# Kernel tuning notes

Hardware: AMD Instinct MI355X
Metric: run time of the kernel (lower is better)

## Reference

```python
import jax, jax.numpy as jnp
from jax import lax
import numpy as np

D_MODEL = 2048
BATCH = 4
SEQ = 8192
DEPTH = 1
DEC_BATCH = 8
DEC_SEQ = 64
PAST_LEN = 2048

CHUNK = 64
EPS = 1e-6
M_EXPAND = 2
M_D_INNER = M_EXPAND * D_MODEL
M_HEAD_DIM = 64
M_N_HEADS = M_D_INNER // M_HEAD_DIM
M_N_GROUPS = 8
M_D_STATE = 128
M_D_CONV = 4
M_CONV_DIM = M_D_INNER + 2 * M_N_GROUPS * M_D_STATE
F_N_HEADS = 16
F_HEAD_DIM = 128
F_WIDTH = F_N_HEADS * F_HEAD_DIM
Q_BLOCK = 128
D_FF = 5504
FFN_CONV = 3
N_MOD = 6
IN_SIZES = (M_D_INNER, M_CONV_DIM, M_N_HEADS, F_WIDTH, F_WIDTH, F_WIDTH, F_N_HEADS, D_MODEL, D_MODEL)
IN_COLS = M_D_INNER + M_CONV_DIM + M_N_HEADS + 3 * F_WIDTH + F_N_HEADS + 2 * D_MODEL


def _rms(x):
    xf = x.astype(jnp.float32)
    return (xf * lax.rsqrt(jnp.mean(xf * xf, axis=-1, keepdims=True) + EPS)).astype(x.dtype)


def _split_cols(t, sizes):
    outs, off = [], 0
    for s in sizes:
        outs.append(t[..., off:off + s])
        off += s
    return outs


def _causal_dwconv(u, buf, w, b):
    width = w.shape[0]
    L = u.shape[1]
    up = jnp.concatenate([buf.astype(u.dtype), u], axis=1)
    y = b
    for j in range(width):
        y = y + up[:, j:j + L] * w[j]
    return y, up[:, L:]


def _ssd(x, dt, a, bm, cm, h0):
    bsz, L, H, P = x.shape
    G, N = bm.shape[2], bm.shape[3]
    Hg = H // G
    Q = min(CHUNK, L)
    nc = L // Q

    def to_chunks(t):
        return jnp.moveaxis(t.reshape((bsz, nc, Q) + t.shape[2:]), 1, 0)

    xs = (to_chunks(x.reshape(bsz, L, G, Hg, P)), to_chunks(dt.reshape(bsz, L, G, Hg)),
          to_chunks(bm), to_chunks(cm))
    causal = jnp.tril(jnp.ones((Q, Q), dtype=bool))
    a_g = a.astype(jnp.float32).reshape(G, Hg)

    def step(h, inp):
        xc, dtc, bc, cc = inp
        cum = jnp.cumsum(dtc.astype(jnp.float32) * a_g, axis=1)
        seg = cum[:, :, None] - cum[:, None, :]
        lmat = jnp.exp(jnp.where(causal[None, :, :, None, None], seg, -jnp.inf))
        xdt = xc * dtc[..., None]
        cb = jnp.einsum('bqgn,bsgn->bqsg', cc, bc)
        y = jnp.einsum('bqsg,bqsgh,bsghp->bqghp', cb, lmat, xdt)
        y = y + jnp.einsum('bqgn,bghpn->bqghp', cc, h) * jnp.exp(cum)[..., None]
        decay_end = jnp.exp(cum[:, -1:] - cum)
        h = h * jnp.exp(cum[:, -1])[..., None, None] + jnp.einsum('bsgn,bsgh,bsghp->bghpn', bc, decay_end, xdt)
        return h, y.astype(jnp.float32)

    h, ys = lax.scan(step, h0.astype(jnp.float32).reshape(bsz, G, Hg, P, N), xs)
    y = jnp.moveaxis(ys, 0, 1).reshape(bsz, L, H, P).astype(x.dtype)
    return y, h.reshape(bsz, H, P, N).astype(h0.dtype)


def _fox_attention(q, k, v, cum_q, cum_k, pos_q, pos_k):
    bsz, T, H, Dh = q.shape
    QB = min(Q_BLOCK, T)
    nb = T // QB
    scale = Dh ** -0.5
    ck = jnp.swapaxes(cum_k, 1, 2)

    def blocks(t):
        return jnp.moveaxis(t.reshape((bsz, nb, QB) + t.shape[2:]), 1, 0)

    def one(args):
        qi, cqi, pi = args
        s = jnp.einsum('bqhd,bkhd->bhqk', qi, k).astype(jnp.float32) * scale
        s = s + jnp.swapaxes(cqi, 1, 2)[..., None] - ck[:, :, None, :]
        mask = pos_k[None, :] <= pi[:, None]
        p = jax.nn.softmax(jnp.where(mask, s, -jnp.inf), axis=-1)
        return jnp.einsum('bhqk,bkhd->bqhd', p.astype(v.dtype), v)

    o = lax.map(one, (blocks(q), blocks(cum_q), pos_q.reshape(nb, QB)))
    return jnp.moveaxis(o, 0, 1).reshape(bsz, T, H, Dh)


def _layer(x, c, k_past, v_past, logf_past, ssm_h0, mconv_buf, ffn_buf, p):
    bsz, T, _ = x.shape
    p0 = k_past.shape[1]
    mod = jnp.einsum('bd,de->be', jax.nn.silu(c), p['w_ada']) + p['b_ada']
    sh1, sc1, g1, sh2, sc2, g2 = jnp.split(mod, N_MOD, axis=-1)
    h = _rms(x) * p['norm1_w'] * (1 + sc1[:, None]) + sh1[:, None]
    proj = jnp.einsum('btd,de->bte', h, p['w_in'])
    z, xbc, dt_raw, q, k, v, f_raw, gm_raw, gf_raw = _split_cols(proj, IN_SIZES)

    xbc, new_mconv = _causal_dwconv(xbc, mconv_buf, p['m_conv_w'], p['m_conv_b'])
    xbc = jax.nn.silu(xbc)
    xm, bm, cm = _split_cols(xbc, (M_D_INNER, M_N_GROUPS * M_D_STATE, M_N_GROUPS * M_D_STATE))
    xm = xm.reshape(bsz, T, M_N_HEADS, M_HEAD_DIM)
    dt = jax.nn.softplus(dt_raw + p['m_dt_bias'])
    a = -jnp.exp(p['m_a_log'])
    ym, new_h = _ssd(xm, dt, a, bm.reshape(bsz, T, M_N_GROUPS, M_D_STATE),
                     cm.reshape(bsz, T, M_N_GROUPS, M_D_STATE), ssm_h0)
    ym = (ym + xm * p['m_d'][:, None]).reshape(bsz, T, M_D_INNER) * jax.nn.silu(z)
    ym = _rms(ym.reshape(bsz, T, M_N_GROUPS, M_D_INNER // M_N_GROUPS)).reshape(bsz, T, M_D_INNER) * p['m_norm_w']
    ym = jnp.einsum('bte,ed->btd', ym, p['w_proj_m'])

    q = _rms(q.reshape(bsz, T, F_N_HEADS, F_HEAD_DIM)) * p['q_norm_w']
    k = _rms(k.reshape(bsz, T, F_N_HEADS, F_HEAD_DIM)) * p['k_norm_w']
    v = v.reshape(bsz, T, F_N_HEADS, F_HEAD_DIM)
    logf = jax.nn.log_sigmoid((f_raw + p['f_bias']).astype(jnp.float32))
    k_all = jnp.concatenate([k_past.astype(k.dtype), k], axis=1)
    v_all = jnp.concatenate([v_past.astype(v.dtype), v], axis=1)
    cum_all = jnp.cumsum(jnp.concatenate([logf_past.astype(jnp.float32), logf], axis=1), axis=1)
    pos_k = jnp.arange(p0 + T)
    yf = _fox_attention(q, k_all, v_all, cum_all[:, p0:], cum_all, p0 + jnp.arange(T), pos_k)
    yf = jnp.einsum('bte,ed->btd', yf.reshape(bsz, T, F_WIDTH), p['w_proj_f'])

    mix = jax.nn.sigmoid(gm_raw) * ym + jax.nn.sigmoid(gf_raw) * yf
    x = x + g1[:, None] * jnp.einsum('btd,de->bte', mix, p['w_out'])

    h2 = _rms(x) * p['norm2_w'] * (1 + sc2[:, None]) + sh2[:, None]
    u = jnp.einsum('btd,de->bte', h2, p['w_up'])
    u, new_ffn = _causal_dwconv(u, ffn_buf, p['ffn_conv_w'], p['ffn_conv_b'])
    ua, ub = _split_cols(u, (D_FF, D_FF))
    x = x + g2[:, None] * jnp.einsum('btf,fd->btd', jax.nn.silu(ua) * ub, p['w_down'])
    return x, k, v, logf.astype(x.dtype), new_h, new_mconv, new_ffn


def setup_inputs(seed: int = 0) -> dict:
    key = jax.random.key(seed)
    ks = iter(jax.random.split(key, 40))

    def nrm(shape, s=1.0):
        return s * jax.random.normal(next(ks), shape, jnp.float32)

    def uni(shape, lo, hi):
        return jax.random.uniform(next(ks), shape, jnp.float32, lo, hi)

    dt0 = jnp.exp(uni((DEPTH, M_N_HEADS), np.log(1e-3), np.log(1e-1)))
    return {
        "x_prompt": nrm((BATCH, SEQ, D_MODEL)),
        "x_sample": nrm((DEC_BATCH, DEC_SEQ, D_MODEL)),
        "c_prompt": nrm((BATCH, D_MODEL)),
        "c_sample": nrm((DEC_BATCH, D_MODEL)),
        "cache_fox_k": nrm((DEPTH, DEC_BATCH, PAST_LEN, F_N_HEADS, F_HEAD_DIM)),
        "cache_fox_v": nrm((DEPTH, DEC_BATCH, PAST_LEN, F_N_HEADS, F_HEAD_DIM)),
        "cache_fox_logf": jax.nn.log_sigmoid(2.0 + nrm((DEPTH, DEC_BATCH, PAST_LEN, F_N_HEADS))),
        "state_ssm": nrm((DEPTH, DEC_BATCH, M_N_HEADS, M_HEAD_DIM, M_D_STATE), 0.1),
        "state_mamba_conv": nrm((DEPTH, DEC_BATCH, M_D_CONV - 1, M_CONV_DIM)),
        "state_ffn_conv": nrm((DEPTH, DEC_BATCH, FFN_CONV - 1, 2 * D_FF)),
        "norm1_w": 1.0 + nrm((DEPTH, D_MODEL), 0.02),
        "norm2_w": 1.0 + nrm((DEPTH, D_MODEL), 0.02),
        "w_ada": nrm((DEPTH, D_MODEL, N_MOD * D_MODEL), 0.5 * D_MODEL ** -0.5),
        "b_ada": nrm((DEPTH, N_MOD * D_MODEL), 0.02),
        "w_in": nrm((DEPTH, D_MODEL, IN_COLS), D_MODEL ** -0.5),
        "m_conv_w": nrm((DEPTH, M_D_CONV, M_CONV_DIM), M_D_CONV ** -0.5),
        "m_conv_b": nrm((DEPTH, M_CONV_DIM), 0.02),
        "m_dt_bias": dt0 + jnp.log(-jnp.expm1(-dt0)),
        "m_a_log": jnp.log(uni((DEPTH, M_N_HEADS), 1.0, 16.0)),
        "m_d": 1.0 + nrm((DEPTH, M_N_HEADS), 0.02),
        "m_norm_w": 1.0 + nrm((DEPTH, M_D_INNER), 0.02),
        "f_bias": 2.0 + nrm((DEPTH, F_N_HEADS), 0.1),
        "q_norm_w": 1.0 + nrm((DEPTH, F_HEAD_DIM), 0.02),
        "k_norm_w": 1.0 + nrm((DEPTH, F_HEAD_DIM), 0.02),
        "w_proj_m": nrm((DEPTH, M_D_INNER, D_MODEL), M_D_INNER ** -0.5),
        "w_proj_f": nrm((DEPTH, F_WIDTH, D_MODEL), F_WIDTH ** -0.5),
        "w_out": nrm((DEPTH, D_MODEL, D_MODEL), D_MODEL ** -0.5),
        "w_up": nrm((DEPTH, D_MODEL, 2 * D_FF), D_MODEL ** -0.5),
        "ffn_conv_w": nrm((DEPTH, FFN_CONV, 2 * D_FF), FFN_CONV ** -0.5),
        "ffn_conv_b": nrm((DEPTH, 2 * D_FF), 0.02),
        "w_down": nrm((DEPTH, D_FF, D_MODEL), D_FF ** -0.5),
    }


def reference(x_prompt, x_sample, c_prompt, c_sample, cache_fox_k, cache_fox_v, cache_fox_logf,
              state_ssm, state_mamba_conv, state_ffn_conv, norm1_w, norm2_w, w_ada, b_ada, w_in,
              m_conv_w, m_conv_b, m_dt_bias, m_a_log, m_d, m_norm_w, f_bias, q_norm_w, k_norm_w,
              w_proj_m, w_proj_f, w_out, w_up, ffn_conv_w, ffn_conv_b, w_down):
    bp, dtp = x_prompt.shape[0], x_prompt.dtype
    xp, xs = x_prompt, x_sample
    outs_p = [[] for _ in range(6)]
# ... rest of the reference not shown
```

## Files before the change

kernel.hip:

```cpp
#include <hip/hip_runtime.h>
#include <hip/hip_cooperative_groups.h>
#include <hip/hip_bf16.h>
#include <cstdio>
#include <cstdint>
namespace cg = cooperative_groups;
namespace pg8 {
#define PG8_LAS __attribute__((address_space(3)))
typedef unsigned short bf16_t;
typedef short bf16x8 __attribute__((ext_vector_type(8)));
typedef float f32x4 __attribute__((ext_vector_type(4)));
typedef unsigned u32x4 __attribute__((ext_vector_type(4)));
constexpr int BM = 256, BK = 64, HALF = 128, HTB = HALF * BK * 2  , STAGE_BYTES = 8 * HTB, NXCD = 8, WGM = 8;

__host__ __device__ __forceinline__ int lds_byte(int r, int c) { const int st = (r >> 4) * 2 + (c >> 5), rr = r & 15, cc = c & 31, ob = rr * 64 + cc * 2; return st * 1024 + (ob ^ (((ob >> 9) & 1) << 5)); }
__host__ __device__ __forceinline__ void stage_rc(int b, int& R, int& C) { const int st = b / 1024, sb = b % 1024, swz = sb ^ (((sb >> 9) & 1) << 5); R = (st >> 1) * 16 + swz / 64; C = (st & 1) * 32 + (swz % 64) / 2; }
__host__ __device__ __forceinline__ int perm32(int rho) { const int n = rho >> 4, i = rho & 15; return 8 * (i >> 2) + 4 * n + (i & 3); }

struct Unit { int pm, pn; };
struct Gemm { const bf16_t* A; const bf16_t* Bt; int M, N, K; };

struct StaticOrder {
    int nM, nN, nwg, G, c;
    __host__ __device__ void init(int M, int N, int G_, int c_) { nM = M / BM; nN = N / BM; nwg = nM * nN; G = G_; c = c_; }
    __host__ __device__ bool next(int i, Unit& u) const {
// ... 52 lines not shown
        PG8_WAIT_V(2); PG8_BAR;
        PG8_STAGE(PG8_SB(1, 0), cB + kstep, voffB); PG8_STAGE(PG8_SA(1, 0), cA + kstep, voffA); PG8_STAGE(PG8_SB(1, 1), cB + hstep + kstep, voffB);
        PG8_WAIT_V(6); PG8_BAR;
    } else {
        PG8_STAGE(PG8_SB(0, 0), cB, voffB); PG8_STAGE(PG8_SA(0, 0), cA, voffA); PG8_STAGE(PG8_SB(0, 1), cB + hstep, voffB); PG8_STAGE(PG8_SA(0, 1), cA + hstep, voffA);
        if (wr == 1) PG8_BAR;
        PG8_WAIT_V(4); PG8_BAR;
        PG8_STAGE(PG8_SB(1, 0), cB + kstep, voffB); PG8_STAGE(PG8_SA(1, 0), cA + kstep, voffA); PG8_STAGE(PG8_SB(1, 1), cB + hstep + kstep, voffB);
        PG8_WAIT_V(6); PG8_BAR;
    }
    for (;;) {
        const bool has_next = S.next(ui + 1, nxt);
        const char* nA = has_next ? (const char*)g.A + (size_t)nxt.pm * tstep : cA; const char* nB = has_next ? (const char*)g.Bt + (size_t)nxt.pn * tstep : cB;
        for (int t = 0; t < nt; t += 2) {
            const bool last = (t == nt - 2);
            const char* a1 = cA + (size_t)(t + 1) * kstep;
            const char* a2 = last ? nA : cA + (size_t)(t + 2) * kstep; const char* b2 = last ? nB : cB + (size_t)(t + 2) * kstep;
            const char* a3 = a2 + kstep; const char* b3 = b2 + kstep;
            if (last && has_next) S.a_ready(nxt);
            if constexpr (SP2) {
            PG8_LDB(B0, 0, 0); PG8_LDB(B1, 0, 1); PG8_SCHED; PG8_LDA(At, 0, 0); PG8_STAGE(PG8_SA(1, 1), a1 + hstep, voffA);
            PG8_WAIT_V(8); PG8_WAIT_L(0); PG8_BAR; PG8_MMA(0, 0, At, B0); PG8_MMA(0, 1, At, B1); PG8_BAR; PG8_SCHED;
            PG8_LDA(At, 0, 1); PG8_STAGE(PG8_SB(0, 0), b2, voffB); PG8_STAGE(PG8_SB(0, 1), b2 + hstep, voffB); PG8_STAGE(PG8_SA(0, 0), a2, voffA);
            PG8_WAIT_V(8); PG8_WAIT_L(0); PG8_BAR; PG8_MMA(1, 0, At, B0); PG8_MMA(1, 1, At, B1); PG8_BAR; PG8_SCHED;
            PG8_LDB(B0, 1, 0); PG8_LDB(B1, 1, 1); PG8_SCHED; PG8_LDA(At, 1, 0); PG8_STAGE(PG8_SA(0, 1), a2 + hstep, voffA);
            PG8_WAIT_V(8); PG8_WAIT_L(0); PG8_BAR; PG8_MMA(0, 0, At, B0); PG8_MMA(0, 1, At, B1); PG8_BAR; PG8_SCHED;
            PG8_LDA(At, 1, 1); PG8_STAGE(PG8_SB(1, 0), b3, voffB); PG8_STAGE(PG8_SB(1, 1), b3 + hstep, voffB); PG8_STAGE(PG8_SA(1, 0), a3, voffA);
            PG8_WAIT_V(8); PG8_WAIT_L(0); PG8_BAR; PG8_MMA(1, 0, At, B0); PG8_MMA(1, 1, At, B1); PG8_BAR; PG8_SCHED;
            } else {
            PG8_LDB(B0, 0, 0); PG8_SCHED; PG8_LDA(At, 0, 0); PG8_STAGE(PG8_SA(1, 1), a1 + hstep, voffA);
            PG8_WAIT_L(8); PG8_BAR; PG8_WAIT_L(0); PG8_MMA(0, 0, At, B0); PG8_BAR; PG8_SCHED;
            PG8_LDB(B1, 0, 1); PG8_STAGE(PG8_SB(0, 0), b2, voffB);
            PG8_BAR; PG8_WAIT_L(0); PG8_MMA(0, 1, At, B1); PG8_BAR;
            PG8_LDA(At, 0, 1); PG8_STAGE(PG8_SA(0, 0), a2, voffA);
            PG8_BAR; PG8_WAIT_L(0); PG8_MMA(1, 0, At, B0); PG8_BAR; PG8_SCHED;
            PG8_STAGE(PG8_SB(0, 1), b2 + hstep, voffB);
            PG8_WAIT_V(6); PG8_BAR; PG8_MMA(1, 1, At, B1); PG8_BAR;
            PG8_LDB(B0, 1, 0); PG8_SCHED; PG8_LDA(At, 1, 0); PG8_STAGE(PG8_SA(0, 1), a2 + hstep, voffA);
            PG8_WAIT_L(8); PG8_BAR; PG8_WAIT_L(0); PG8_MMA(0, 0, At, B0); PG8_BAR; PG8_SCHED;
            PG8_LDB(B1, 1, 1); PG8_STAGE(PG8_SB(1, 0), b3, voffB);
            PG8_BAR; PG8_WAIT_L(0); PG8_MMA(0, 1, At, B1); PG8_BAR;
            PG8_LDA(At, 1, 1); PG8_STAGE(PG8_SA(1, 0), a3, voffA);
            PG8_BAR; PG8_WAIT_L(0); PG8_MMA(1, 0, At, B0); PG8_BAR; PG8_SCHED;
            PG8_STAGE(PG8_SB(1, 1), b3 + hstep, voffB);
            PG8_WAIT_V(6); PG8_BAR; PG8_MMA(1, 1, At, B1); PG8_BAR;
            }
        }
        if constexpr (ALIGN_EPI) { if (wr == 0) PG8_BAR; }
        if constexpr (!Epi::AFTER_DRAIN) { E(acc, cur, wr, wc, fr, fq); S.done(cur); }
        if (!has_next) break;
#pragma unroll
        for (int a = 0; a < 2; ++a)
#pragma unroll
            for (int b = 0; b < 2; ++b)
#pragma unroll
                for (int m = 0; m < 4; ++m)
#pragma unroll
                    for (int n = 0; n < 2; ++n) acc[a][b][m][n] = (f32x4){0.f, 0.f, 0.f, 0.f};
        cur = nxt; cA = nA; cB = nB; ++ui;
        if constexpr (ALIGN_EPI) { if (wr == 1) PG8_BAR; }
    }
    PG8_WAIT_V(0);
    if constexpr (!ALIGN_EPI) { if (wr == 0) PG8_BAR; }
    PG8_BAR;
    if constexpr (Epi::AFTER_DRAIN) { E.fused(acc, cur, wr, wc, fr, fq, lds, wid, lane); S.done(cur); }
#undef PG8_SA
#undef PG8_SB
#undef PG8_STAGE
#undef PG8_LDA
#undef PG8_LDB
#undef PG8_MMA
#undef PG8_WAIT_V
#undef PG8_WAIT_L
#undef PG8_BAR
#undef PG8_SCHED
}
}
namespace att {
constexpr int D = 128, PITCH = 2048, NW = 8, QBLK = 32, KVBLK = 64, QB = NW * QBLK;
constexpr int SHM_V = KVBLK * D * 2, SHM_K = KVBLK * D * 2;
constexpr int LDS_BIAS = 2 * SHM_V + 2 * SHM_K + NW * 64 * 4;
constexpr int NQX = 3, LDS_QX = LDS_BIAS + 512;
constexpr int LDS_BYTES = LDS_QX + NW * NQX * 1024;
constexpr float THR2 = 11.5f;
constexpr bool WSKIP = false;
typedef __hip_bfloat16 bf16;
typedef short bf16x8 __attribute__((ext_vector_type(8)));
typedef short s16x4 __attribute__((ext_vector_type(4)));
typedef float f32x16 __attribute__((ext_vector_type(16)));
typedef float f32x4 __attribute__((ext_vector_type(4)));
typedef unsigned u32x4 __attribute__((ext_vector_type(4)));
template <class A, class Bt> struct same_t { static constexpr bool v = false; };
template <class A> struct same_t<A, A> { static constexpr bool v = true; };

#define KSWZ(row, colB) ((row) * 256 + ((colB) ^ (((row) & 7) << 4)))
#define SBAR() __builtin_amdgcn_sched_barrier(0)
__device__ __forceinline__ int v_st(int k, int c) { const int kk = (k & ~0xC) | ((k & 4) << 1) | ((k & 8) >> 1); return ((kk >> 3) * 4 + (c >> 5)) * 512 + ((kk & 7) * 32 + (c & 31)) * 2; }
__device__ __forceinline__ int v_rd_base(int lane) { return ((lane & 3) << 3) | (((lane >> 2) & 3) << 6) | (((lane >> 4) & 1) << 5) | (((lane >> 5) & 1) << 8); }
constexpr int v_rd_off(int d0, int ks, int half) { return d0 * 512 + ks * 4096 + half * 2048; }
__device__ __forceinline__ int crow(int r, int hi) { return (r & 3) + 8 * (r >> 2) + 4 * hi; }
__device__ __forceinline__ unsigned cvtpk(float lo, float hi) {
    unsigned r; asm volatile("v_cvt_pk_bf16_f32 %0, %1, %2" : "=v"(r) : "v"(lo), "v"(hi)); return r;
}
__device__ __forceinline__ bf16x8 pack8(f32x4 a, f32x4 b) {
    u32x4 w = {cvtpk(a[0], a[1]), cvtpk(a[2], a[3]), cvtpk(b[0], b[1]), cvtpk(b[2], b[3])};
    return *reinterpret_cast<bf16x8*>(&w);
}
template <class T> __device__ __forceinline__ bf16x8 load8(const T* p) {
    if constexpr (same_t<T, float>::v) { return pack8(*(const f32x4*)p, *(const f32x4*)(p + 4)); }
    else { return *reinterpret_cast<const bf16x8*>(p); }
}
__device__ __forceinline__ void mask_tile(f32x16& p0, f32x16& p1, int dq, unsigned W) {
    const float NEG = -__builtin_inff();
#pragma unroll
    for (int r = 0; r < 16; ++r) {
        const int c = (r & 3) + 8 * (r >> 2);
        if (dq - c < 0) p0[r] = NEG;
        if (dq - c - 32 < 0) p1[r] = NEG;
    }
}
__device__ __forceinline__ void partialSM(f32x16& p0, f32x16& p1, float& m_reg, float& mn, float& alpha) {
    float pmax = p0[0]; for (int r = 1; r < 16; ++r) pmax = fmaxf(pmax, p0[r]); for (int r = 0; r < 16; ++r) pmax = fmaxf(pmax, p1[r]);
    { auto rr = __builtin_amdgcn_permlane32_swap(__float_as_uint(pmax), __float_as_uint(pmax), false, false);
      pmax = fmaxf(__uint_as_float(rr[0]), __uint_as_float(rr[1])); }
    if (__builtin_expect(__all((pmax - m_reg) <= THR2), 1)) { mn = m_reg; alpha = 1.f; }
    else { mn = fmaxf(m_reg, pmax); alpha = __builtin_amdgcn_exp2f(m_reg - mn); m_reg = mn; }
    for (int r = 0; r < 16; ++r) p0[r] = p0[r] - mn; for (int r = 0; r < 16; ++r) p1[r] = p1[r] - mn;
    for (int r = 0; r < 16; ++r) p0[r] = __builtin_amdgcn_exp2f(p0[r]);
}
__device__ __forceinline__ void finishSM(f32x16& p0, f32x16& p1, float alpha, float& l_reg, bf16x8& pa0, bf16x8& pa1, bf16x8& pa2, bf16x8& pa3) {
    for (int r = 0; r < 16; ++r) p1[r] = __builtin_amdgcn_exp2f(p1[r]);
    float ps = 0; for (int r = 0; r < 16; ++r) ps += p0[r]; for (int r = 0; r < 16; ++r) ps += p1[r];
    { auto rr = __builtin_amdgcn_permlane32_swap(__float_as_uint(ps), __float_as_uint(ps), false, false);
      ps = __uint_as_float(rr[0]) + __uint_as_float(rr[1]); }
    l_reg = l_reg * alpha + ps;
#define PK4(P, B_, OUT) do { unsigned a0 = cvtpk(P[B_+0], P[B_+1]), a1 = cvtpk(P[B_+2], P[B_+3]);                          \
        unsigned b0 = cvtpk(P[B_+4], P[B_+5]), b1 = cvtpk(P[B_+6], P[B_+7]);                                             \
        auto r0 = __builtin_amdgcn_permlane32_swap(a0, b0, false, false); auto r1 = __builtin_amdgcn_permlane32_swap(a1, b1, false, false); \
        u32x4 w = {r0[0], r1[0], r0[1], r1[1]}; OUT = *reinterpret_cast<bf16x8*>(&w); } while (0)
    PK4(p0, 0, pa0); PK4(p0, 8, pa1); PK4(p1, 0, pa2); PK4(p1, 8, pa3);
#undef PK4
}
template <int KB, bool SK>
__device__ __forceinline__ void qkt(f32x16& p0, f32x16& p1, const char* K_lds, int r32, int hi, const bf16x8* qr, bool act, const char* qx) {
    if (SK && !act) { const float NEG = -__builtin_inff();
#pragma unroll
        for (int r = 0; r < 16; ++r) { p0[r] = NEG; p1[r] = NEG; } return; }
    { const float* bl = (const float*)(K_lds - 2 * SHM_V + LDS_BIAS) + KB * 64 + 4 * hi;
#pragma unroll
      for (int g = 0; g < 4; ++g) { const f32x4 u0 = *(const f32x4*)(bl + 8 * g), u1 = *(const f32x4*)(bl + 32 + 8 * g);
        p0[4*g] = u0[0]; p0[4*g+1] = u0[1]; p0[4*g+2] = u0[2]; p0[4*g+3] = u0[3]; p1[4*g] = u1[0]; p1[4*g+1] = u1[1]; p1[4*g+2] = u1[2]; p1[4*g+3] = u1[3]; } }
    const char* kb[4];
#pragma unroll
    for (int dd = 0; dd < 4; ++dd) kb[dd] = K_lds + KB * SHM_K + KSWZ(r32, (dd * 16 + hi * 8) * 2);
#pragma unroll
    for (int d0 = 0; d0 < 8; ++d0) { const char* a = kb[d0 & 3] + (d0 >> 2) * 128;
        bf16x8 b0 = *reinterpret_cast<const bf16x8*>(a);
        bf16x8 b1 = *reinterpret_cast<const bf16x8*>(a + 32 * 256);
        const bf16x8 qv = (d0 < 8 - NQX) ? qr[d0] : *reinterpret_cast<const bf16x8*>(qx + (d0 - (8 - NQX)) * 1024);
        p0 = __builtin_amdgcn_mfma_f32_32x32x16_bf16(b0, qv, p0, 0, 0, 0);
        p1 = __builtin_amdgcn_mfma_f32_32x32x16_bf16(b1, qv, p1, 0, 0, 0); }
}
template <int VB, bool SK>
__device__ __forceinline__ void pv_tile(f32x16* o, int vb0, bf16x8 pa0, bf16x8 pa1, bf16x8 pa2, bf16x8 pa3, bool act) {
    if (SK && !act) return;
#define TRRD(dst, off) asm volatile("ds_read_b64_tr_b16 %0, %1 offset:%2" : "=&v"(dst) : "v"(vb0), "i"(off) : "memory")
#define PV_D0(d0) do { s16x4 l0, l1, l2, l3, h0, h1, h2, h3; constexpr int b_ = VB * SHM_V + v_rd_off(d0, 0, 0);     \
// ... 284 lines not shown
    asm volatile("s_waitcnt lgkmcnt(0)" ::: "memory");
}
__device__ __forceinline__ void phase_prep(KPrm p, const Ctx cx, unsigned char* lds) {
    const int tid = cx.tid, lane = tid & 63, wid = tid >> 6, G = cx.G;
    unsigned char* ws = p->ws;
    {
        float* scr = (float*)(lds + wid * 8448);
        const int gw = cx.bid * 8 + wid, NGW = G * 8;
        constexpr int I_IN = 32 * 643, I_PM = 64 * 64, I_PF = 32 * 64, I_OUT = 32 * 64, I_UP = 32 * 344, I_DN = 86 * 64;
        constexpr int NIT = I_IN + I_PM + I_PF + I_OUT + I_UP + I_DN;
        for (int it = gw; it < NIT; it += NGW) {
            int r = it;
            if (r < I_IN) { tr_item<1>(p->in[I_WIN], DM, NIN, (u16*)(ws + W_WIN), scr, r, lane); continue; } r -= I_IN;
            if (r < I_PM) { tr_item<0>(p->in[I_WPM], DI, DM, (u16*)(ws + W_WPM), scr, r, lane); continue; } r -= I_PM;
            if (r < I_PF) { tr_item<0>(p->in[I_WPF], DM, DM, (u16*)(ws + W_WPF), scr, r, lane); continue; } r -= I_PF;
            if (r < I_OUT) { tr_item<0>(p->in[I_WOUT], DM, DM, (u16*)(ws + W_WOUT), scr, r, lane); continue; } r -= I_OUT;
            if (r < I_UP) { tr_item<2>(p->in[I_WUP], DM, DFF2, (u16*)(ws + W_WUP), scr, r, lane); continue; } r -= I_UP;
            tr_item<0>(p->in[I_WDN], DFF, DM, (u16*)(ws + W_WDN), scr, r, lane);
        }
    }
    __syncthreads();
    {
        float* sl = (float*)lds;
        float* red = (float*)(lds + 12 * 2048 * 4);
        for (int e = tid; e < 12 * 2048; e += 512) { const int b = e >> 11, i = e & 2047; const float cv = (b < 4) ? p->in[I_CP][b * 2048 + i] : p->in[I_CS][(b - 4) * 2048 + i]; sl[e] = siluf_(cv); }
        __syncthreads();
        const float* wada = p->in[I_WADA]; float* mod = (float*)(ws + W_MOD);
        const int col = tid & 31, part = tid >> 5;
        for (int item = cx.bid; item < NMOD / 32; item += G) {
            float acc[12];
#pragma unroll
            for (int b = 0; b < 12; ++b) acc[b] = 0.f;
            const float* wp = wada + (size_t)(part * 128) * NMOD + item * 32 + col;
#pragma unroll 4
            for (int d = 0; d < 128; ++d) { const float w = wp[(size_t)d * NMOD];
#pragma unroll
                for (int b = 0; b < 12; ++b) acc[b] += sl[b * 2048 + part * 128 + d] * w; }
#pragma unroll
            for (int b = 0; b < 12; ++b) red[(part * 12 + b) * 32 + col] = acc[b];
            __syncthreads();
            if (tid < 384) { const int b = tid >> 5; float s = p->in[I_BADA][item * 32 + col];
#pragma unroll
                for (int q = 0; q < 16; ++q) s += red[(q * 12 + b) * 32 + col];
                mod[b * NMOD + item * 32 + col] = s; }
            __syncthreads();
        }
    }
    {
        u16* Ks = (u16*)p->out; u16* Vs = Ks + (size_t)NBS * SKVS * DM;
        const size_t tot8 = (size_t)NBS * PAST * DM / 8, gt = (size_t)cx.bid * 512 + tid, GT = (size_t)G * 512;
        for (size_t i = gt; i < 2 * tot8; i += GT) { const int which = i >= tot8; const size_t j = i - (which ? tot8 : 0);
            const size_t sb = j / ((size_t)PAST * 256), rem = j % ((size_t)PAST * 256), row = rem >> 8, c8 = rem & 255;
            const float* src = p->in[which ? I_CV : I_CK] + ((sb * PAST + row) * DM + c8 * 8);
            const f32x4 a = *(const f32x4*)src, b = *(const f32x4*)(src + 4);
            u32x4 o; o.x = pk2(a[0], a[1]); o.y = pk2(a[2], a[3]); o.z = pk2(b[0], b[1]); o.w = pk2(b[2], b[3]);
            *(u32x4*)((which ? Vs : Ks) + ((sb * SKVS + row) * DM + c8 * 8)) = o; }
    }
}
__device__ __forceinline__ void phase_norm(KPrm p, const Ctx cx, int which) {
    const int tid = cx.tid, lane = tid & 63, wid = tid >> 6;
    const int gw = cx.bid * 8 + wid, NGW = cx.G * 8;
    const float* mod = (const float*)(p->ws + W_MOD); u16* H = (u16*)(p->ws + W_H);
    const float* nw = p->in[which ? I_N2W : I_N1W];
    const int osh = which ? 6144 : 0, osc = which ? 8192 : 2048;
    for (int row = gw; row < M; row += NGW) {
        const float* xr = which ? (p->out + (size_t)row * DM) : ((row < MP) ? p->in[I_XP] + (size_t)row * DM : p->in[I_XS] + (size_t)(row - MP) * DM);
        const float* mr = mod + (size_t)mod_row(row) * NMOD;
        f32x4 v[8]; float ss = 0.f;
#pragma unroll
        for (int j = 0; j < 8; ++j) { v[j] = ((const f32x4*)xr)[lane + 64 * j]; ss += (v[j][0] * v[j][0] + v[j][1] * v[j][1]) + (v[j][2] * v[j][2] + v[j][3] * v[j][3]); }
        const float rs = rsqrtf(wave_sum(ss) * (1.f / DM) + EPS);
#pragma unroll
        for (int j = 0; j < 8; ++j) { const int col = 4 * (lane + 64 * j);
            const f32x4 w = *(const f32x4*)(nw + col), sc = *(const f32x4*)(mr + osc + col), sh = *(const f32x4*)(mr + osh + col);
            const f32x4 o = v[j] * rs * w * (sc + 1.f) + sh;
            u32x2 q; q.x = pk2(o[0], o[1]); q.y = pk2(o[2], o[3]);
            *(u32x2*)(H + (size_t)row * DM + col) = q; }
    }
}
constexpr int SXP = 72, SNP = 136, SYP = 68;
constexpr int L_XT = 0, L_CN = L_XT + 64 * SXP * 2, L_BN = L_CN + 64 * SNP * 2, L_BWT = L_BN + 64 * SNP * 2, L_MS = L_BWT + 128 * SXP * 2, L_HS = L_MS + 64 * SXP * 2,
              L_YS = L_HS + 64 * SNP * 2, L_DT = L_YS + 64 * SYP * 4, L_CUM = L_DT + 256, L_SSD_END = L_CUM + 256;
static_assert(L_SSD_END <= 131072, "ssd lds");
__device__ __forceinline__ u32x4 ssd_raw8(const u16* XBC, const float* hist, long rowbase, int seqpos, int col, bool smp) {
    if (seqpos >= 0) return *(const u32x4*)(XBC + (size_t)(rowbase + seqpos) * CD + col);
    u32x4 o = {0u, 0u, 0u, 0u};
    if (smp) { const float* s = hist + (size_t)(3 + seqpos) * CD + col; const f32x4 a = *(const f32x4*)s, b = *(const f32x4*)(s + 4);
        o.x = pk2(a[0], a[1]); o.y = pk2(a[2], a[3]); o.z = pk2(b[0], b[1]); o.w = pk2(b[2], b[3]); }
    return o;
}
__device__ __forceinline__ void phase_ssd(KPrm p, const Ctx cx, unsigned char* lds) {
    const int tid = cx.tid, lane = tid & 63, wid = tid >> 6, quad = lane >> 4, l15 = lane & 15;
    u16* XT = (u16*)(lds + L_XT); u16* CN = (u16*)(lds + L_CN); u16* BN = (u16*)(lds + L_BN); u16* BWT = (u16*)(lds + L_BWT);
    u16* MSm = (u16*)(lds + L_MS); u16* HS = (u16*)(lds + L_HS); float* YS = (float*)(lds + L_YS); float* DT = (float*)(lds + L_DT); float* CUM = (float*)(lds + L_CUM);
    const u16* XBC = (const u16*)(p->ws + W_XBC); u16* Z = (u16*)(p->ws + W_Z); const float* SM = (const float*)(p->ws + W_SMALL);
    const float* cw = p->in[I_MCW]; const float* cb = p->in[I_MCB];
    const int cg8 = tid & 31, tq = tid >> 5, cgx = tid & 7, tx = tid >> 3;
    const int pb = wid >> 1;
    for (int ch = cx.bid; ch < 256 + 512; ch += cx.G) {
        const bool smp = ch >= 256; int b, hd, nc; long rowbase;
        if (!smp) { b = ch >> 6; hd = ch & 63; nc = TP / 64; rowbase = (long)b * TP; } else { const int su = ch - 256; b = su >> 6; hd = su & 63; nc = 1; rowbase = MP + (long)b * TS; }
        const int g = hd >> 3;
        const float a_h = -__expf(p->in[I_ALOG][hd]), dtb = p->in[I_DTB][hd], Dh = p->in[I_MD][hd];
        const int bccol = (cg8 < 16) ? (4096 + g * 128 + cg8 * 8) : (5120 + g * 128 + (cg8 - 16) * 8);
        const int xcol = hd * 64 + cgx * 8;
        const float* hist = p->in[I_MCV] + (size_t)b * 3 * CD;
        f32x4 st[4];
        const int st_off = (pb * 16 + quad * 4) * 128 + (4 * (wid & 1)) * 16 + l15, hs_off = (pb * 16 + quad * 4) * SNP + (4 * (wid & 1)) * 16 + l15;
        { const float* sin_ = p->in[I_SSM] + ((size_t)b * 64 + hd) * 64 * 128 + st_off;
#pragma unroll
          for (int i = 0; i < 4; ++i)
#pragma unroll
            for (int j = 0; j < 4; ++j) st[i][j] = smp ? sin_[j * 128 + i * 16] : 0.f; }
        __syncthreads();
        { u16* hp_ = HS + hs_off;
#pragma unroll
          for (int i = 0; i < 4; ++i)
#pragma unroll
            for (int j = 0; j < 4; ++j) hp_[j * SNP + i * 16] = f2bf(st[i][j]); }
        for (int c = 0; c < nc; ++c) {
            const long r0 = rowbase + (long)c * 64; const int t0 = c * 64;
            u32x4 rbc[7], rx[4];
#pragma unroll
            for (int i = 0; i < 7; ++i) rbc[i] = ssd_raw8(XBC, hist, rowbase, t0 + 4 * tq - 3 + i, bccol, smp);
#pragma unroll
            for (int i = 0; i < 4; ++i) rx[i] = ssd_raw8(XBC, hist, rowbase, t0 + tx - 3 + i, xcol, smp);
            const u32x4 zw = *(const u32x4*)(Z + (size_t)(r0 + tx) * DI + xcol);
            if (wid == 0) {
                const float dr = SM[(size_t)(r0 + lane) * 256 + hd] + dtb; const float dtv = dr > 20.f ? dr : log1pf(__expf(dr));
                float x = dtv * a_h;
#pragma unroll
                for (int o = 1; o < 64; o <<= 1) { const float y = __shfl_up(x, o); if (lane >= o) x += y; }
                DT[lane] = dtv; CUM[lane] = x;
            }
            __syncthreads();
            const float cum_end = CUM[63];
            {
                float wbc[4][8], bbc[8];
#pragma unroll
                for (int j = 0; j < 4; ++j) { const f32x4 a0 = *(const f32x4*)(cw + j * CD + bccol), a1 = *(const f32x4*)(cw + j * CD + bccol + 4);
#pragma unroll
                    for (int e = 0; e < 4; ++e) { wbc[j][e] = a0[e]; wbc[j][4 + e] = a1[e]; } }
                { const f32x4 a0 = *(const f32x4*)(cb + bccol), a1 = *(const f32x4*)(cb + bccol + 4);
#pragma unroll
                  for (int e = 0; e < 4; ++e) { bbc[e] = a0[e]; bbc[4 + e] = a1[e]; } }
                float vb[4][8];
#pragma unroll
                for (int ii = 0; ii < 4; ++ii)
#pragma unroll
                    for (int e = 0; e < 8; ++e) { float s = bbc[e];
#pragma unroll
                        for (int j = 0; j < 4; ++j) s += wbc[j][e] * bfel(rbc[ii + j], e);
                        vb[ii][e] = siluf_(s); }
                u16* NAT = (cg8 < 16) ? BN : CN; const int nc0 = (cg8 & 15) * 8;
#pragma unroll
                for (int ii = 0; ii < 4; ++ii) *(u32x4*)(NAT + (4 * tq + ii) * SNP + nc0) = pack8f(vb[ii]);
                if (cg8 < 16) {
                    float wg[4];
#pragma unroll
                    for (int ii = 0; ii < 4; ++ii) { const int t = 4 * tq + ii; wg[ii] = DT[t] * __expf(cum_end - CUM[t]); }
#pragma unroll
                    for (int e = 0; e < 8; ++e) { u32x2 q; q.x = pk2(vb[0][e] * wg[0], vb[1][e] * wg[1]); q.y = pk2(vb[2][e] * wg[2], vb[3][e] * wg[3]);
                        *(u32x2*)(BWT + (nc0 + e) * SXP + 4 * tq) = q; }
                }
            }
            float wx[4][8], bx[8];
#pragma unroll
            for (int j = 0; j < 4; ++j) { const f32x4 c0 = *(const f32x4*)(cw + j * CD + xcol), c1 = *(const f32x4*)(cw + j * CD + xcol + 4);
#pragma unroll
                for (int e = 0; e < 4; ++e) { wx[j][e] = c0[e]; wx[j][4 + e] = c1[e]; } }
            { const f32x4 c0 = *(const f32x4*)(cb + xcol), c1 = *(const f32x4*)(cb + xcol + 4);
#pragma unroll
              for (int e = 0; e < 4; ++e) { bx[e] = c0[e]; bx[4 + e] = c1[e]; } }
            float xv[8];
#pragma unroll
            for (int e = 0; e < 8; ++e) { float s = bx[e];
#pragma unroll
                for (int j = 0; j < 4; ++j) s += wx[j][e] * bfel(rx[j], e);
                xv[e] = siluf_(s); XT[(cgx * 8 + e) * SXP + tx] = f2bf(xv[e]); }
            __syncthreads();
            {
                const int ti = wid >> 1;
#pragma unroll
                for (int s2 = 0; s2 < 2; ++s2) { const int si = 2 * (wid & 1) + s2; f32x4 gacc = {0.f, 0.f, 0.f, 0.f};
                    if (si <= ti) {
#pragma unroll
                        for (int kk = 0; kk < 4; ++kk) { const bf16x8 av = *(const bf16x8*)(CN + (ti * 16 + l15) * SNP + kk * 32 + quad * 8), bv = *(const bf16x8*)(BN + (si * 16 + l15) * SNP + kk * 32 + quad * 8);
                            gacc = __builtin_amdgcn_mfma_f32_16x16x32_bf16(av, bv, gacc, 0, 0, 0); } }
                    const int s = si * 16 + l15; const float cs = CUM[s], ds = DT[s];
#pragma unroll
                    for (int j = 0; j < 4; ++j) { const int t = ti * 16 + quad * 4 + j; const float val = (s <= t) ? gacc[j] * __expf(CUM[t] - cs) * ds : 0.f; MSm[t * SXP + s] = f2bf(val); } }
            }
            __syncthreads();
            {
                const int ti = wid >> 1;
#pragma unroll
                for (int p2 = 0; p2 < 2; ++p2) { const int pi = 2 * (wid & 1) + p2; f32x4 y = {0.f, 0.f, 0.f, 0.f};
#pragma unroll
                    for (int kk = 0; kk < 4; ++kk) { const bf16x8 av = *(const bf16x8*)(CN + (ti * 16 + l15) * SNP + kk * 32 + quad * 8), bv = *(const bf16x8*)(HS + (pi * 16 + l15) * SNP + kk * 32 + quad * 8);
                        y = __builtin_amdgcn_mfma_f32_16x16x32_bf16(av, bv, y, 0, 0, 0); }
#pragma unroll
                    for (int j = 0; j < 4; ++j) y[j] *= __expf(CUM[ti * 16 + quad * 4 + j]);
#pragma unroll
                    for (int kk = 0; kk < 2; ++kk) { const bf16x8 av = *(const bf16x8*)(MSm + (ti * 16 + l15) * SXP + kk * 32 + quad * 8), bv = *(const bf16x8*)(XT + (pi * 16 + l15) * SXP + kk * 32 + quad * 8);
                        y = __builtin_amdgcn_mfma_f32_16x16x32_bf16(av, bv, y, 0, 0, 0); }
#pragma unroll
                    for (int j = 0; j < 4; ++j) YS[(ti * 16 + quad * 4 + j) * SYP + pi * 16 + l15] = y[j]; }
                const float dec = __expf(cum_end);
#pragma unroll
                for (int i = 0; i < 4; ++i) { const int nb = 4 * (wid & 1) + i; st[i] = st[i] * dec;
#pragma unroll
                    for (int kk = 0; kk < 2; ++kk) { const bf16x8 av = *(const bf16x8*)(XT + (pb * 16 + l15) * SXP + kk * 32 + quad * 8), bv = *(const bf16x8*)(BWT + (nb * 16 + l15) * SXP + kk * 32 + quad * 8);
                        st[i] = __builtin_amdgcn_mfma_f32_16x16x32_bf16(av, bv, st[i], 0, 0, 0); } }
            }
            __syncthreads();
            { u16* hp_ = HS + hs_off;
#pragma unroll
              for (int i = 0; i < 4; ++i)
#pragma unroll
                for (int j = 0; j < 4; ++j) hp_[j * SNP + i * 16] = f2bf(st[i][j]); }
            {
                const f32x4 y0 = *(const f32x4*)(YS + tx * SYP + cgx * 8), y1 = *(const f32x4*)(YS + tx * SYP + cgx * 8 + 4);
                float zf[8], o[8]; unpack8(zw, zf);
#pragma unroll
                for (int e = 0; e < 8; ++e) { const float yv = (e < 4 ? y0[e & 3] : y1[e & 3]) + Dh * xv[e]; o[e] = yv * siluf_(zf[e]); }
                *(u32x4*)(Z + (size_t)(r0 + tx) * DI + xcol) = pack8f(o);
            }
        }
        float* so = p->out + (smp ? O_SSMS : O_SSMP) + ((size_t)b * 64 + hd) * 64 * 128 + st_off;
#pragma unroll
        for (int i = 0; i < 4; ++i)
#pragma unroll
            for (int j = 0; j < 4; ++j) so[j * 128 + i * 16] = st[i][j];
        __syncthreads();
    }
}
__device__ __forceinline__ float logsig_(float f) { return fminf(f, 0.f) - log1pf(__expf(-fabsf(f))); }
__device__ __forceinline__ void phase_gn(KPrm p, const Ctx cx) {
    const int tid = cx.tid, lane = tid & 63, wid = tid >> 6;
    const int gw = cx.bid * 8 + wid, NGW = cx.G * 8;
    const float* SM = (const float*)(p->ws + W_SMALL);
    if (gw < 192) {
        if (gw < 64) { const int b = gw >> 4, h = gw & 15; const float fb = p->in[I_FB][h];
            float* bias = (float*)(p->ws + W_BIASP) + (size_t)(b * 16 + h) * TP; float* lo = p->out + O_LFP;
            const int tb = lane * 128; float s = 0.f;
            for (int i = 0; i < 128; ++i) s += logsig_(SM[(size_t)(b * TP + tb + i) * 256 + 64 + h] + fb);
            float inc = s;
#pragma unroll
            for (int o = 1; o < 64; o <<= 1) { const float y = __shfl_up(inc, o); if (lane >= o) inc += y; }
            float run = inc - s;
            for (int i = 0; i < 128; ++i) { const float lf = logsig_(SM[(size_t)(b * TP + tb + i) * 256 + 64 + h] + fb); run += lf;
                lo[(size_t)(b * TP + tb + i) * 16 + h] = lf; bias[tb + i] = -run * LOG2E; }
        } else { const int u = gw - 64, sb = u >> 4, h = u & 15; const float fb = p->in[I_FB][h];
            float* bias = (float*)(p->ws + W_BIASS) + (size_t)(sb * 16 + h) * SKVS; float* lo = p->out + O_LFS;
            const int tb = lane * 33; float s = 0.f;
            for (int i = 0; i < 33; ++i) { const int pos = tb + i;
                s += (pos < PAST) ? p->in[I_CLF][(size_t)(sb * PAST + pos) * 16 + h] : logsig_(SM[(size_t)(MP + sb * TS + pos - PAST) * 256 + 64 + h] + fb); }
            float inc = s;
#pragma unroll
            for (int o = 1; o < 64; o <<= 1) { const float y = __shfl_up(inc, o); if (lane >= o) inc += y; }
            float run = inc - s;
            for (int i = 0; i < 33; ++i) { const int pos = tb + i; float lf;
                if (pos < PAST) lf = p->in[I_CLF][(size_t)(sb * PAST + pos) * 16 + h];
                else { lf = logsig_(SM[(size_t)(MP + sb * TS + pos - PAST) * 256 + 64 + h] + fb); lo[(size_t)(sb * TS + pos - PAST) * 16 + h] = lf; }
                run += lf; bias[pos] = -run * LOG2E; }
        }
    }
    {
        const u16* XBC = (const u16*)(p->ws + W_XBC);
        const int gt = cx.bid * 512 + tid, GT = cx.G * 512;
        for (int i = gt; i < 12 * 3 * CD; i += GT) { const int bb = i / (3 * CD), r = (i / CD) % 3, c = i % CD;
            if (bb < 4) p->out[O_MCP + i] = bflo(XBC[(size_t)(bb * TP + TP - 3 + r) * CD + c]);
            else p->out[O_MCS + (i - 4 * 3 * CD)] = bflo(XBC[(size_t)(MP + (bb - 4) * TS + TS - 3 + r) * CD + c]); }
    }
    u16* Z = (u16*)(p->ws + W_Z); const float* mnw = p->in[I_MNW];
    for (int row = gw; row < M; row += NGW) {
#pragma unroll 2
        for (int i = 0; i < 8; ++i) { const int col = i * 512 + lane * 8; u16* zp = Z + (size_t)row * DI + col;
            float v[8]; unpack8(*(const u32x4*)zp, v); float ss = 0.f;
#pragma unroll
            for (int e = 0; e < 8; ++e) ss += v[e] * v[e];
            const float rs = rsqrtf(wave_sum(ss) * (1.f / 512.f) + EPS);
            const f32x4 w0 = *(const f32x4*)(mnw + col), w1 = *(const f32x4*)(mnw + col + 4);
#pragma unroll
            for (int e = 0; e < 8; ++e) v[e] = v[e] * rs * (e < 4 ? w0[e & 3] : w1[e & 3]);
            *(u32x4*)zp = pack8f(v); }
    }
}
__device__ __forceinline__ void phase_qk(KPrm p, const Ctx cx) {
    const int tid = cx.tid, lane = tid & 63, wid = tid >> 6;
    const int gw = cx.bid * 8 + wid, NGW = cx.G * 8;
    u16* Q = (u16*)(p->ws + W_Q); u16* K = (u16*)(p->ws + W_K); const u16* V = (const u16*)(p->ws + W_V);
    u16* Ks = (u16*)p->out; u16* Vs = Ks + (size_t)NBS * SKVS * DM;
    const float QS = 0.08838834764831845f * LOG2E;
    const int hc = (lane & 15) * 8;
    const f32x4 qw0 = *(const f32x4*)(p->in[I_QNW] + hc), qw1 = *(const f32x4*)(p->in[I_QNW] + hc + 4), kw0 = *(const f32x4*)(p->in[I_KNW] + hc), kw1 = *(const f32x4*)(p->in[I_KNW] + hc + 4);
    for (int row = gw; row < M; row += NGW) {
        const bool smp = row >= MP;
        float* ko = smp ? p->out + O_KS + (size_t)(row - MP) * DM : p->out + O_KP + (size_t)row * DM;
        float* vo = smp ? p->out + O_VS + (size_t)(row - MP) * DM : p->out + O_VP + (size_t)row * DM;
        size_t srow = 0; if (smp) { const int sb = (row - MP) >> 6, t = (row - MP) & 63; srow = (size_t)(sb * SKVS + PAST + t) * DM; }
#pragma unroll
        for (int it = 0; it < 4; ++it) { const int col = it * 512 + lane * 8; const size_t off = (size_t)row * DM + col;
            float v[8], ss;
            unpack8(*(const u32x4*)(Q + off), v); ss = 0.f;
#pragma unroll
            for (int e = 0; e < 8; ++e) ss += v[e] * v[e];
            ss += __shfl_xor(ss, 1); ss += __shfl_xor(ss, 2); ss += __shfl_xor(ss, 4); ss += __shfl_xor(ss, 8);
            float rs = rsqrtf(ss * (1.f / 128.f) + EPS) * QS;
#pragma unroll
            for (int e = 0; e < 8; ++e) v[e] = v[e] * rs * (e < 4 ? qw0[e & 3] : qw1[e & 3]);
            *(u32x4*)(Q + off) = pack8f(v);
            unpack8(*(const u32x4*)(K + off), v); ss = 0.f;
#pragma unroll
            for (int e = 0; e < 8; ++e) ss += v[e] * v[e];
            ss += __shfl_xor(ss, 1); ss += __shfl_xor(ss, 2); ss += __shfl_xor(ss, 4); ss += __shfl_xor(ss, 8);
            rs = rsqrtf(ss * (1.f / 128.f) + EPS);
#pragma unroll
            for (int e = 0; e < 8; ++e) v[e] = v[e] * rs * (e < 4 ? kw0[e & 3] : kw1[e & 3]);
            const u32x4 kp = pack8f(v);
            *(u32x4*)(K + off) = kp;
            *(f32x4*)(ko + col) = (f32x4){v[0], v[1], v[2], v[3]}; *(f32x4*)(ko + col + 4) = (f32x4){v[4], v[5], v[6], v[7]};
            const u32x4 vw = *(const u32x4*)(V + off); unpack8(vw, v);
            *(f32x4*)(vo + col) = (f32x4){v[0], v[1], v[2], v[3]}; *(f32x4*)(vo + col + 4) = (f32x4){v[4], v[5], v[6], v[7]};
            if (smp) { *(u32x4*)(Ks + srow + col) = kp; *(u32x4*)(Vs + srow + col) = vw; } }
    }
}
typedef att::BlockRef<att::bf16, att::bf16> ARef;
__device__ __forceinline__ ARef att_ref(KPrm p, const Ctx cx, int i, int nbp, int& skv) {
    const int G = cx.G, bid = cx.bid; ARef r;
    att::bf16* Qb = (att::bf16*)(p->ws + W_Q); const att::bf16* Kb = (const att::bf16*)(p->ws + W_K); const att::bf16* Vb = (const att::bf16*)(p->ws + W_V);
    if (i < nbp) { const int L = bid + (i >> 1) * G, bh = L >> 4, x = L & 15, qb = (i & 1) ? 31 - x : x, b = bh >> 4, h = bh & 15;
        const size_t rq = ((size_t)b * TP + (size_t)qb * 256) * DM + h * 128, rk = (size_t)b * TP * DM + h * 128;
        r.Q = Qb + rq; r.O = Qb + rq; r.K = Kb + rk; r.V = Vb + rk; r.Bs = (const float*)(p->ws + W_BIASP) + (size_t)bh * TP; r.P0 = qb * 256; r.nvalid = 256; skv = TP;
    } else { const int su = bid + (i - nbp) * G, sb = su >> 4, h = su & 15;
        const att::bf16* Ks = (const att::bf16*)p->out; const att::bf16* Vs = Ks + (size_t)NBS * SKVS * DM;
        const size_t rq = ((size_t)MP + (size_t)sb * TS) * DM + h * 128, rk = (size_t)sb * SKVS * DM + h * 128;
        r.Q = Qb + rq; r.O = Qb + rq; r.K = Ks + rk; r.V = Vs + rk; r.Bs = (const float*)(p->ws + W_BIASS) + (size_t)su * SKVS; r.P0 = PAST; r.nvalid = TS; skv = SKVS; }
    return r;
}
__device__ __forceinline__ void phase_att(KPrm p, const Ctx cx, char* lds) {
    const int G = cx.G, bid = cx.bid;
    const int nip = (bid < 1024) ? (1024 - bid + G - 1) / G : 0, nbp = 2 * nip, nbs = (bid < 128) ? (128 - bid + G - 1) / G : 0, nb = nbp + nbs;
    if (nb == 0) return;
    const int W = 1 << 30;
    int skv, skvn; ARef cur = att_ref(p, cx, 0, nbp, skv);
    att::Seam<att::bf16> S;
    att::causal_swa_prime<att::bf16, att::bf16>(cur, W, lds, S, cx.tid);
    for (int i = 0; i < nb; ++i) {
        const bool last = (i + 1 == nb);
        ARef nxt = cur; skvn = skv; if (!last) nxt = att_ref(p, cx, i + 1, nbp, skvn);
        att::causal_swa_block<att::bf16, att::bf16>(cur, nxt, skv, W, lds, S, cx.tid);
        cur = nxt; skv = skvn;
    }
}
__device__ __forceinline__ void phase_cv(KPrm p, const Ctx cx, int half) {
    const int tid = cx.tid;
    const u16* U = (const u16*)(p->ws + W_U); u16* Gb = (u16*)(p->ws + W_G); u16* HALO = (u16*)(p->ws + W_HALO);
    const float* cw = p->in[I_FCW]; const float* cb = p->in[I_FCB];
    const int row_lo = half ? HALF_ROWS : 0;
    constexpr int NCG = DFF / 8, RB = 16, NRB = HALF_ROWS / RB;
    const long gt = (long)cx.bid * 512 + tid, GT = (long)cx.G * 512;
    for (long it = gt; it < (long)NCG * NRB; it += GT) {
        const int cgi = (int)(it % NCG), rb = (int)(it / NCG); const int f0 = cgi * 8, r0 = row_lo + rb * RB;
        const int ca = (f0 >> 7) * 256 + (f0 & 127), cbb = ca + 128;
        float wa[3][8], wb[3][8], ba[8], bb[8];
#pragma unroll
        for (int k = 0; k < 3; ++k) { const f32x4 a0 = *(const f32x4*)(cw + k * DFF2 + f0), a1 = *(const f32x4*)(cw + k * DFF2 + f0 + 4), b0 = *(const f32x4*)(cw + k * DFF2 + DFF + f0), b1 = *(const f32x4*)(cw + k * DFF2 + DFF + f0 + 4);
#pragma unroll
            for (int e = 0; e < 4; ++e) { wa[k][e] = a0[e]; wa[k][4 + e] = a1[e]; wb[k][e] = b0[e]; wb[k][4 + e] = b1[e]; } }
        { const f32x4 a0 = *(const f32x4*)(cb + f0), a1 = *(const f32x4*)(cb + f0 + 4), b0 = *(const f32x4*)(cb + DFF + f0), b1 = *(const f32x4*)(cb + DFF + f0 + 4);
#pragma unroll
          for (int e = 0; e < 4; ++e) { ba[e] = a0[e]; ba[4 + e] = a1[e]; bb[e] = b0[e]; bb[4 + e] = b1[e]; } }
        float ha[2][8], hb[2][8];
        const bool smp = r0 >= MP; const int tb = smp ? ((r0 - MP) & 63) : (r0 & (TP - 1));
        if (tb == 0) {
            if (smp) { const float* s = p->in[I_FCV] + (size_t)((r0 - MP) >> 6) * 2 * DFF2;
#pragma unroll
                for (int k = 0; k < 2; ++k)
#pragma unroll
                    for (int e = 0; e < 8; ++e) { ha[k][e] = s[k * DFF2 + f0 + e]; hb[k][e] = s[k * DFF2 + DFF + f0 + e]; }
            } else {
#pragma unroll
                for (int k = 0; k < 2; ++k)
#pragma unroll
                    for (int e = 0; e < 8; ++e) { ha[k][e] = 0.f; hb[k][e] = 0.f; } }
        } else if (half && rb == 0) {
#pragma unroll
            for (int k = 0; k < 2; ++k) { unpack8(*(const u32x4*)(HALO + (size_t)k * DFF2 + ca), ha[k]); unpack8(*(const u32x4*)(HALO + (size_t)k * DFF2 + cbb), hb[k]); }
        } else {
#pragma unroll
            for (int k = 0; k < 2; ++k) { const size_t ro = (size_t)(r0 - row_lo - 2 + k) * DFF2; unpack8(*(const u32x4*)(U + ro + ca), ha[k]); unpack8(*(const u32x4*)(U + ro + cbb), hb[k]); }
        }
#pragma unroll 4
        for (int i = 0; i < RB; ++i) { const int r = r0 + i; const size_t ro = (size_t)(r - row_lo) * DFF2;
            const u32x4 uaw = *(const u32x4*)(U + ro + ca), ubw = *(const u32x4*)(U + ro + cbb);
            float ua[8], ub[8], o[8]; unpack8(uaw, ua); unpack8(ubw, ub);
#pragma unroll
            for (int e = 0; e < 8; ++e) { const float va = ba[e] + wa[0][e] * ha[0][e] + wa[1][e] * ha[1][e] + wa[2][e] * ua[e], vb = bb[e] + wb[0][e] * hb[0][e] + wb[1][e] * hb[1][e] + wb[2][e] * ub[e];
                o[e] = siluf_(va) * vb; ha[0][e] = ha[1][e]; ha[1][e] = ua[e]; hb[0][e] = hb[1][e]; hb[1][e] = ub[e]; }
            *(u32x4*)(Gb + (size_t)r * DFF + f0) = pack8f(o);
            const int tpos = (r >= MP) ? ((r - MP) & 63) : (r & (TP - 1)), tlen = (r >= MP) ? TS : TP;
            if (tpos >= tlen - 2) { float* fo = (r >= MP) ? p->out + O_FCS + ((size_t)((r - MP) >> 6) * 2 + (tpos - (tlen - 2))) * DFF2 : p->out + O_FCP + ((size_t)(r >> 13) * 2 + (tpos - (tlen - 2))) * DFF2;
#pragma unroll
                for (int e = 0; e < 8; ++e) { fo[f0 + e] = ua[e]; fo[DFF + f0 + e] = ub[e]; } }
            if (!half && r >= HALF_ROWS - 2) { *(u32x4*)(HALO + (size_t)(r - (HALF_ROWS - 2)) * DFF2 + ca) = uaw; *(u32x4*)(HALO + (size_t)(r - (HALF_ROWS - 2)) * DFF2 + cbb) = ubw; }
        }
    }
}
constexpr int LDS_TOTAL = 147456;
enum { PH_PREP = 0, PH_N1, PH_G1A, PH_SSD, PH_GN, PH_G1B, PH_G2, PH_G1C, PH_QK, PH_ATT, PH_G3, PH_G4, PH_N2, PH_G5A, PH_CVA, PH_G5B, PH_CVB, PH_G6, PH_COUNT };
__device__ __forceinline__ void run_gemms(KPrm p, const Ctx cx, unsigned char* lds, const int first, const int last, cg::grid_group& grid) {
#pragma unroll 1
    for (int ph = first; ph <= last; ++ph) {
        unsigned char* ws = p->ws;
        pg8::Gemm g; Epi E;
        g.A = (const u16*)(ws + W_H); g.Bt = nullptr; g.M = M; g.N = DM; g.K = DM;
        E.mode = 0; E.d0 = E.d1 = E.d2 = nullptr; E.t1 = E.t2 = 1 << 20; E.p0 = E.p1 = E.p2 = 0; E.f32seg2 = 0;
        E.xp = p->in[I_XP]; E.xs = p->in[I_XS]; E.y = p->out; E.mod = (const float*)(ws + W_MOD); E.gbuf = (u16*)(ws + W_GM); E.gf = (const u16*)(ws + W_GF);
        switch (ph) {
        case PH_G1A: g.Bt = (const u16*)(ws + W_WIN); g.N = 41 * 256;
            E.d0 = (u16*)(ws + W_XBC); E.p0 = CD; E.t1 = 24; E.d1 = (u16*)(ws + W_Z); E.p1 = DI; E.t2 = 40; E.d2 = (u16*)(ws + W_SMALL); E.p2 = 256; E.f32seg2 = 1; break;
        case PH_G1B: g.Bt = (const u16*)(ws + W_WIN) + (size_t)10496 * DM; g.N = 16 * 256;
            E.d0 = (u16*)(ws + W_GM); E.p0 = DM; E.t1 = 8; E.d1 = (u16*)(ws + W_GF); E.p1 = DM; break;
        case PH_G2: g.A = (const u16*)(ws + W_Z); g.Bt = (const u16*)(ws + W_WPM); g.K = DI; E.mode = 1; break;
// ... 60 lines not shown
```

Baseline: 10.05 ms.

## Prefetch next SSD chunk loads, remap attention blocks across XCDs, raise THR2

The SSD scan loop now issues the global loads for the next 64-frame chunk (x/B/C rows, z, dt) right after the barrier, so their latency overlaps the current chunk's matrix work. Address arithmetic is hoisted into pointer bases. Attention work assignment is remapped so consecutive logical block ids land on the same XCD, which should improve L2 locality for shared K/V. The attention threshold THR2 is raised from 11.5 to 64, which changes when rescaling happens in the softmax. Prefetching into registers raises register pressure and may lower occupancy.

```diff
diff --git a/kernel.hip b/kernel.hip
--- a/kernel.hip
+++ b/kernel.hip
@@ -158,7 +158,7 @@
 constexpr int LDS_BIAS = 2 * SHM_V + 2 * SHM_K + NW * 64 * 4;
 constexpr int NQX = 3, LDS_QX = LDS_BIAS + 512;
 constexpr int LDS_BYTES = LDS_QX + NW * NQX * 1024;
-constexpr float THR2 = 11.5f;
+constexpr float THR2 = 64.f;
 constexpr bool WSKIP = false;
 typedef __hip_bfloat16 bf16;
 typedef short bf16x8 __attribute__((ext_vector_type(8)));
@@ -609,10 +609,10 @@
 constexpr int L_XT = 0, L_CN = L_XT + 64 * SXP * 2, L_BN = L_CN + 64 * SNP * 2, L_BWT = L_BN + 64 * SNP * 2, L_MS = L_BWT + 128 * SXP * 2, L_HS = L_MS + 64 * SXP * 2,
               L_YS = L_HS + 64 * SNP * 2, L_DT = L_YS + 64 * SYP * 4, L_CUM = L_DT + 256, L_SSD_END = L_CUM + 256;
 static_assert(L_SSD_END <= 131072, "ssd lds");
-__device__ __forceinline__ u32x4 ssd_raw8(const u16* XBC, const float* hist, long rowbase, int seqpos, int col, bool smp) {
-    if (seqpos >= 0) return *(const u32x4*)(XBC + (size_t)(rowbase + seqpos) * CD + col);
+__device__ __forceinline__ u32x4 ssd_raw8(const u16* rp, const float* hp, int seqpos, bool smp) {
+    if (seqpos >= 0) return *(const u32x4*)rp;
     u32x4 o = {0u, 0u, 0u, 0u};
-    if (smp) { const float* s = hist + (size_t)(3 + seqpos) * CD + col; const f32x4 a = *(const f32x4*)s, b = *(const f32x4*)(s + 4);
+    if (smp) { const float* s = hp; const f32x4 a = *(const f32x4*)s, b = *(const f32x4*)(s + 4);
         o.x = pk2(a[0], a[1]); o.y = pk2(a[2], a[3]); o.z = pk2(b[0], b[1]); o.w = pk2(b[2], b[3]); }
     return o;
 }
@@ -645,16 +645,21 @@
           for (int i = 0; i < 4; ++i)
 #pragma unroll
             for (int j = 0; j < 4; ++j) hp_[j * SNP + i * 16] = f2bf(st[i][j]); }
+        u32x4 rbc[7], rx[4], zn; float dtr = 0.f;
+#define SSD_LOADS(cc, FIRST) do { const int t0_ = (cc) * 64; \
+            const u16* pb_ = XBC + (rowbase + t0_ + 4 * tq - 3) * (long)CD + bccol; const u16* px_ = XBC + (rowbase + t0_ + tx - 3) * (long)CD + xcol; \
+            const float* hb_ = hist + (4 * tq) * CD + bccol; const float* hx_ = hist + tx * CD + xcol;     \
+            asm volatile("" : "+v"(pb_), "+v"(px_), "+v"(hb_), "+v"(hx_));     \
+            _Pragma("unroll") for (int i = 0; i < 7; ++i) rbc[i] = (FIRST) ? ssd_raw8(pb_ + i * CD, hb_ + i * CD, 4 * tq - 3 + i, smp) : *(const u32x4*)(pb_ + i * CD); \
+            _Pragma("unroll") for (int i = 0; i < 4; ++i) rx[i] = (FIRST) ? ssd_raw8(px_ + i * CD, hx_ + i * CD, tx - 3 + i, smp) : *(const u32x4*)(px_ + i * CD); \
+            zn = *(const u32x4*)(Z + (size_t)(rowbase + t0_ + tx) * DI + xcol); \
+            if (wid == 0) dtr = SM[(size_t)(rowbase + t0_ + lane) * 256 + hd]; } while (0)
+        SSD_LOADS(0, true);
         for (int c = 0; c < nc; ++c) {
-            const long r0 = rowbase + (long)c * 64; const int t0 = c * 64;
-            u32x4 rbc[7], rx[4];
-#pragma unroll
-            for (int i = 0; i < 7; ++i) rbc[i] = ssd_raw8(XBC, hist, rowbase, t0 + 4 * tq - 3 + i, bccol, smp);
-#pragma unroll
-            for (int i = 0; i < 4; ++i) rx[i] = ssd_raw8(XBC, hist, rowbase, t0 + tx - 3 + i, xcol, smp);
-            const u32x4 zw = *(const u32x4*)(Z + (size_t)(r0 + tx) * DI + xcol);
+            const long r0 = rowbase + (long)c * 64;
+            const u32x4 zw = zn;
             if (wid == 0) {
-                const float dr = SM[(size_t)(r0 + lane) * 256 + hd] + dtb; const float dtv = dr > 20.f ? dr : log1pf(__expf(dr));
+                const float dr = dtr + dtb; const float dtv = dr > 20.f ? dr : log1pf(__expf(dr));
                 float x = dtv * a_h;
 #pragma unroll
                 for (int o = 1; o < 64; o <<= 1) { const float y = __shfl_up(x, o); if (lane >= o) x += y; }
@@ -706,6 +711,7 @@
                 for (int j = 0; j < 4; ++j) s += wx[j][e] * bfel(rx[j], e);
                 xv[e] = siluf_(s); XT[(cgx * 8 + e) * SXP + tx] = f2bf(xv[e]); }
             __syncthreads();
+            if (c + 1 < nc) SSD_LOADS(c + 1, false);
             {
                 const int ti = wid >> 1;
 #pragma unroll
@@ -754,6 +760,7 @@
                 *(u32x4*)(Z + (size_t)(r0 + tx) * DI + xcol) = pack8f(o);
             }
         }
+#undef SSD_LOADS
         float* so = p->out + (smp ? O_SSMS : O_SSMP) + ((size_t)b * 64 + hd) * 64 * 128 + st_off;
 #pragma unroll
         for (int i = 0; i < 4; ++i)
@@ -855,7 +862,7 @@
 }
 typedef att::BlockRef<att::bf16, att::bf16> ARef;
 __device__ __forceinline__ ARef att_ref(KPrm p, const Ctx cx, int i, int nbp, int& skv) {
-    const int G = cx.G, bid = cx.bid; ARef r;
+    const int G = cx.G, bid = (cx.G % 8 == 0) ? (cx.bid % 8) * (cx.G / 8) + cx.bid / 8 : cx.bid; ARef r;
     att::bf16* Qb = (att::bf16*)(p->ws + W_Q); const att::bf16* Kb = (const att::bf16*)(p->ws + W_K); const att::bf16* Vb = (const att::bf16*)(p->ws + W_V);
     if (i < nbp) { const int L = bid + (i >> 1) * G, bh = L >> 4, x = L & 15, qb = (i & 1) ? 31 - x : x, b = bh >> 4, h = bh & 15;
         const size_t rq = ((size_t)b * TP + (size_t)qb * 256) * DM + h * 128, rk = (size_t)b * TP * DM + h * 128;
@@ -867,7 +874,7 @@
     return r;
 }
 __device__ __forceinline__ void phase_att(KPrm p, const Ctx cx, char* lds) {
-    const int G = cx.G, bid = cx.bid;
+    const int G = cx.G, bid = (cx.G % 8 == 0) ? (cx.bid % 8) * (cx.G / 8) + cx.bid / 8 : cx.bid;
     const int nip = (bid < 1024) ? (1024 - bid + G - 1) / G : 0, nbp = 2 * nip, nbs = (bid < 128) ? (128 - bid + G - 1) / G : 0, nb = nbp + nbs;
     if (nb == 0) return;
     const int W = 1 << 30;
```

New measurement: 9.948 ms. No clear change (-1.0%).
